# Kernel tuning notes

Hardware: AMD Instinct MI355X
Metric: run time of the kernel (lower is better)

## Reference

```python
"""Two post-norm (DeepNorm) hybrid decoder layers with parallel head groups.

Each layer reads the residual stream x (B, S, D) and applies ONE combined input
projection. Its output columns are partitioned among three causal token mixers,
and each mixer carries its own SiLU gate path of its own width:
  A) short gated convolution (8 channel groups, 512 ch): B * conv3(C * h)
  B) multi-head latent attention (8 heads, low-rank q / kv, decoupled rotary key)
  C) RWKV-7 time mixing (8 heads x 64, data-dependent decay, DPLR state update)
The gated branch outputs are concatenated (512 + 1024 + 512 = 2048) and sent
through ONE output projection. The residual update is
x <- LayerNorm(alpha * x + out), with alpha = (2*DEPTH)^(1/4).
Inputs:  x (BATCH, SEQ, D_MODEL) float32, positions (BATCH, SEQ) int32, per-layer
         weights stacked on a leading DEPTH axis.
Output:  (BATCH, SEQ, D_MODEL).
"""
import jax, jax.numpy as jnp
from jax import lax

D_MODEL = 2048
BATCH = 2
SEQ = 16384
DEPTH = 2

CONV_DIM = 512
CONV_K = 3
MLA_HEADS = 8
QK_NOPE = 128
QK_ROPE = 64
QK_HEAD = QK_NOPE + QK_ROPE
V_DIM = 128
MLA_DIM = MLA_HEADS * V_DIM
Q_LORA = 512
KV_LORA = 256
ROPE_THETA = 10000.0
Q_BLOCK = 128
RWKV_HEADS = 8
RWKV_N = 64
RWKV_DIM = RWKV_HEADS * RWKV_N
DECAY_LORA = 64
A_LORA = 64
RWKV_SHIFT_SIZES = (RWKV_DIM, DECAY_LORA, RWKV_DIM, RWKV_DIM, A_LORA)
RWKV_SHIFT_DIM = 3 * RWKV_DIM + DECAY_LORA + A_LORA
RWKV_GN_EPS = 64e-5
MIX_DIM = CONV_DIM + MLA_DIM + RWKV_DIM
IN_SIZES = (CONV_DIM, CONV_DIM, CONV_DIM, CONV_DIM,
            Q_LORA, KV_LORA, QK_ROPE, MLA_DIM,
            RWKV_SHIFT_DIM, RWKV_DIM)
IN_TOTAL = sum(IN_SIZES)
LN_EPS = 1e-5
RMS_EPS = 1e-6
DEEPNORM_ALPHA = (2 * DEPTH) ** 0.25
DEEPNORM_BETA = (8 * DEPTH) ** -0.25


def _split(u, sizes):
    idx, acc = [], 0
    for s in sizes[:-1]:
        acc += s
        idx.append(acc)
    return jnp.split(u, idx, axis=-1)


def _layer_norm(x, g, b):
    xf = x.astype(jnp.float32)
    mu = jnp.mean(xf, -1, keepdims=True)
    var = jnp.mean(jnp.square(xf - mu), -1, keepdims=True)
    return ((xf - mu) * lax.rsqrt(var + LN_EPS)).astype(x.dtype) * g + b


def _rms_norm(x, g):
    xf = x.astype(jnp.float32)
    return (xf * lax.rsqrt(jnp.mean(xf * xf, -1, keepdims=True) + RMS_EPS)).astype(x.dtype) * g


def _causal_shift(u, n):
    return jnp.pad(u, ((0, 0), (n, 0), (0, 0)))[:, :u.shape[1]]


def _rope(x, cos, sin):
    x1, x2 = jnp.split(x, 2, axis=-1)
    return jnp.concatenate([x1 * cos - x2 * sin, x2 * cos + x1 * sin], axis=-1)


def _short_conv_branch(b_gate, c_gate, h, gate, conv_w):
    u = c_gate * h
    S = u.shape[1]
    up = jnp.pad(u, ((0, 0), (CONV_K - 1, 0), (0, 0)))
    y = sum(conv_w[j] * up[:, j:j + S] for j in range(CONV_K))
    return b_gate * y * jax.nn.silu(gate)


def _causal_block_attention(q, k, v):
    B, S, H, D = q.shape
    n_blk = S // Q_BLOCK
    scale = D ** -0.5
    q_blocks = q.reshape(B, n_blk, Q_BLOCK, H, D).transpose(1, 0, 2, 3, 4)
    k_pos = jnp.arange(S)

    def one_block(args):
        qb, blk = args
        s = jnp.einsum('bqhd,bkhd->bhqk', qb, k, preferred_element_type=jnp.float32) * scale
        q_pos = blk * Q_BLOCK + jnp.arange(Q_BLOCK)
        s = jnp.where(k_pos[None, :] <= q_pos[:, None], s, -jnp.inf)
        p = jax.nn.softmax(s, axis=-1).astype(v.dtype)
        return jnp.einsum('bhqk,bkhd->bqhd', p, v)

    o = lax.map(one_block, (q_blocks, jnp.arange(n_blk)))
    return o.transpose(1, 0, 2, 3, 4).reshape(B, S, H, v.shape[-1])


def _mla_branch(c_q, c_kv, k_pe, gate, q_norm_g, w_uq, kv_norm_g, w_ukv, cos, sin):
    B, S, _ = c_q.shape
    q = (_rms_norm(c_q, q_norm_g) @ w_uq).reshape(B, S, MLA_HEADS, QK_HEAD)
    q_nope, q_pe = q[..., :QK_NOPE], q[..., QK_NOPE:]
    kv = (_rms_norm(c_kv, kv_norm_g) @ w_ukv).reshape(B, S, MLA_HEADS, QK_NOPE + V_DIM)
    k_nope, v = kv[..., :QK_NOPE], kv[..., QK_NOPE:]
    q = jnp.concatenate([q_nope, _rope(q_pe, cos, sin)], axis=-1)
    k_pe = _rope(k_pe[:, :, None, :], cos, sin)
    k = jnp.concatenate([k_nope, jnp.broadcast_to(k_pe, (B, S, MLA_HEADS, QK_ROPE))], axis=-1)
    o = _causal_block_attention(q, k, v)
    return o.reshape(B, S, MLA_DIM) * jax.nn.silu(gate)


def _rwkv7_scan(r, decay, k, v, a_vec, b_vec):
    B, S, H, N = r.shape
    xs = tuple(t.astype(jnp.float32).transpose(1, 0, 2, 3) for t in (r, decay, k, v, a_vec, b_vec))

    def step(state, inp):
        r_t, w_t, k_t, v_t, a_t, b_t = inp
        sa = jnp.einsum('bhvk,bhk->bhv', state, a_t)
        state = (state * w_t[:, :, None, :] + sa[..., None] * b_t[:, :, None, :]
                 + v_t[..., None] * k_t[:, :, None, :])
        return state, jnp.einsum('bhvk,bhk->bhv', state, r_t)

    s0 = jnp.zeros((B, H, N, N), jnp.float32)
    _, y = lax.scan(step, s0, xs)
    return y.transpose(1, 0, 2, 3).astype(r.dtype)


def _rwkv7_branch(shift_cols, gate, mu, w0, w2, a0, a2, k_k, k_a, r_k, gn_g, gn_b):
    B, S, _ = shift_cols.shape
    xs = shift_cols + (_causal_shift(shift_cols, 1) - shift_cols) * mu
    r, wd, k, v, ad = _split(xs, RWKV_SHIFT_SIZES)
    w = -jax.nn.softplus(-(w0 + jnp.tanh(wd) @ w2)) - 0.5
    decay = jnp.exp(-jnp.exp(w.astype(jnp.float32)))
    a = jax.nn.sigmoid(a0 + ad @ a2)
    kk = (k * k_k).reshape(B, S, RWKV_HEADS, RWKV_N).astype(jnp.float32)
    kk = (kk / jnp.maximum(jnp.linalg.norm(kk, axis=-1, keepdims=True), 1e-12)).astype(k.dtype)
    k = k * (1 + (a - 1) * k_a)
    hs = lambda t: t.reshape(B, S, RWKV_HEADS, RWKV_N)
    r, k, v, a, decay = hs(r), hs(k), hs(v), hs(a), hs(decay)
    y = _rwkv7_scan(r, decay, k, v, -kk, kk * a)
    yf = y.astype(jnp.float32)
    ym = jnp.mean(yf, -1, keepdims=True)
    yv = jnp.mean(jnp.square(yf - ym), -1, keepdims=True)
    y = ((yf - ym) * lax.rsqrt(yv + RWKV_GN_EPS)).astype(v.dtype)
    y = y * gn_g.reshape(RWKV_HEADS, RWKV_N) + gn_b.reshape(RWKV_HEADS, RWKV_N)
    y = y + jnp.sum(r * k * r_k, axis=-1, keepdims=True) * v
    return y.reshape(B, S, RWKV_DIM) * jax.nn.silu(gate)


def setup_inputs(seed: int = 0) -> dict:
    key = jax.random.key(seed)
    ks = jax.random.split(key, 24)
    n = lambda i, shape: jax.random.normal(ks[i], shape, jnp.float32)
    L = DEPTH
    x = n(0, (BATCH, SEQ, D_MODEL))
    positions = (jnp.arange(SEQ, dtype=jnp.int32)[None, :]
                 + jax.random.randint(ks[1], (BATCH, 1), 0, 4096, dtype=jnp.int32))
    return {
        "x": x,
        "positions": positions,
        "w_in": n(2, (L, D_MODEL, IN_TOTAL)) * D_MODEL ** -0.5,
        "conv_w": n(3, (L, CONV_K, CONV_DIM)) * CONV_K ** -0.5,
        "q_norm_g": 1.0 + 0.02 * n(4, (L, Q_LORA)),
        "w_uq": n(5, (L, Q_LORA, MLA_HEADS * QK_HEAD)) * Q_LORA ** -0.5,
        "kv_norm_g": 1.0 + 0.02 * n(6, (L, KV_LORA)),
        "w_ukv": n(7, (L, KV_LORA, MLA_HEADS * (QK_NOPE + V_DIM))) * KV_LORA ** -0.5,
        "rwkv_mu": jax.random.uniform(ks[8], (L, RWKV_SHIFT_DIM), jnp.float32),
        "rwkv_w0": 0.3 * n(9, (L, RWKV_DIM)),
        "rwkv_w2": n(10, (L, DECAY_LORA, RWKV_DIM)) * 0.5 * DECAY_LORA ** -0.5,
        "rwkv_a0": 0.3 * n(11, (L, RWKV_DIM)),
        "rwkv_a2": n(12, (L, A_LORA, RWKV_DIM)) * 0.5 * A_LORA ** -0.5,
        "rwkv_k_k": 0.85 + 0.05 * n(13, (L, RWKV_DIM)),
        "rwkv_k_a": 1.0 + 0.05 * n(14, (L, RWKV_DIM)),
        "rwkv_r_k": 0.1 * n(15, (L, RWKV_HEADS, RWKV_N)),
        "rwkv_gn_g": 1.0 + 0.02 * n(16, (L, RWKV_DIM)),
        "rwkv_gn_b": 0.02 * n(17, (L, RWKV_DIM)),
        "w_out": n(18, (L, MIX_DIM, D_MODEL)) * MIX_DIM ** -0.5 * DEEPNORM_BETA,
        "ln_g": 1.0 + 0.02 * n(19, (L, D_MODEL)),
        "ln_b": 0.02 * n(20, (L, D_MODEL)),
    }


def reference(x, positions, w_in, conv_w, q_norm_g, w_uq, kv_norm_g, w_ukv,
              rwkv_mu, rwkv_w0, rwkv_w2, rwkv_a0, rwkv_a2, rwkv_k_k, rwkv_k_a,
              rwkv_r_k, rwkv_gn_g, rwkv_gn_b, w_out, ln_g, ln_b):
    inv_freq = ROPE_THETA ** (-jnp.arange(0, QK_ROPE, 2, dtype=jnp.float32) / QK_ROPE)
    ang = positions.astype(jnp.float32)[..., None] * inv_freq
    cos = jnp.cos(ang)[:, :, None, :].astype(x.dtype)
    sin = jnp.sin(ang)[:, :, None, :].astype(x.dtype)

    for l in range(DEPTH):
        u = x @ w_in[l]
        (cb, cc, ch, cg, cq, ckv, kpe, mg, rcols, rg) = _split(u, IN_SIZES)
        y_conv = _short_conv_branch(cb, cc, ch, cg, conv_w[l])
        y_mla = _mla_branch(cq, ckv, kpe, mg, q_norm_g[l], w_uq[l],
                            kv_norm_g[l], w_ukv[l], cos, sin)
        y_rwkv = _rwkv7_branch(rcols, rg, rwkv_mu[l], rwkv_w0[l], rwkv_w2[l],
                               rwkv_a0[l], rwkv_a2[l], rwkv_k_k[l], rwkv_k_a[l],
                               rwkv_r_k[l], rwkv_gn_g[l], rwkv_gn_b[l])
        mix = jnp.concatenate([y_conv, y_mla, y_rwkv], axis=-1)
        x = _layer_norm(DEEPNORM_ALPHA * x + mix @ w_out[l], ln_g[l], ln_b[l])
    return x
```

## Files before the change

### kernel.hip

```cpp
#include <hip/hip_runtime.h>
#include <hip/hip_cooperative_groups.h>
#include <cstdio>
#include <cstdint>
#include <cmath>
namespace cg = cooperative_groups;

#define LAS __attribute__((address_space(3)))
typedef unsigned short bf16_t;
typedef short bf16x8 __attribute__((ext_vector_type(8)));
typedef short s16x4 __attribute__((ext_vector_type(4)));
typedef float f32x4 __attribute__((ext_vector_type(4)));
typedef float f32x2 __attribute__((ext_vector_type(2)));
typedef float f32x16 __attribute__((ext_vector_type(16)));
typedef unsigned u32x4 __attribute__((ext_vector_type(4)));
typedef unsigned u32x2 __attribute__((ext_vector_type(2)));
typedef __bf16 bf16x2_t __attribute__((ext_vector_type(2)));

constexpr int T = 32768, SEQ = 16384, DM = 2048, NIN = 6080, LDU = 6144, DEPTH = 2;
constexpr int C_CB = 0, C_CC = 512, C_CH = 1024, C_CG = 1536, C_CQ = 2048, C_CKV = 2560, C_KPE = 2816, C_MG = 2880, C_RC = 3904, C_RG = 5568;
constexpr int NHEAD = 8;
constexpr float LN_EPS = 1e-5f, RMS_EPS = 1e-6f, GN_EPS = 64e-5f;
constexpr float ALPHA = 1.4142135623730951f;
constexpr float QSCALE = 0.07216878364870323f * 1.4426950408889634f;

// ... 200 lines not shown
    }
};
struct EpiColScale {
    static constexpr bool PERM = true;
    bf16_t* O; int ldc; const float* cs;
    __device__ __forceinline__ void operator()(const f32x4 (&acc)[2][2][4][2], const Unit& u, int wr, int wc, int fr, int fq) const {
        const int row0 = u.pm * BM + wr * 64 + fr, col0 = u.pn * BM + wc * 32 + 8 * fq;
        f32x4 sv[2][2];
#pragma unroll
        for (int bj = 0; bj < 2; ++bj)
#pragma unroll
            for (int n = 0; n < 2; ++n) sv[bj][n] = *(const f32x4*)(cs + col0 + bj * HALF + 4 * n);
#pragma unroll
        for (int ai = 0; ai < 2; ++ai)
#pragma unroll
            for (int m = 0; m < 4; ++m) { bf16_t* rowp = O + (size_t)(row0 + ai * HALF + m * 16) * ldc + col0;
#pragma unroll
                for (int bj = 0; bj < 2; ++bj) { const f32x4 v0 = acc[ai][bj][m][0] * sv[bj][0], v1 = acc[ai][bj][m][1] * sv[bj][1];
                    u32x4 w; w.x = pk2(v0[0], v0[1]); w.y = pk2(v0[2], v0[3]); w.z = pk2(v1[0], v1[1]); w.w = pk2(v1[2], v1[3]);
                    *(u32x4*)(rowp + bj * HALF) = w; }
                asm volatile("" ::: "memory"); }
    }
};
struct EpiRes {
    static constexpr bool PERM = false;
    float* C; const float* res;
    __device__ __forceinline__ void operator()(const f32x4 (&acc)[2][2][4][2], const Unit& u, int wr, int wc, int fr, int fq) const {
        const int row0 = u.pm * BM + wr * 64 + fr, col0 = u.pn * BM + wc * 32 + 4 * fq;
#pragma unroll
        for (int ai = 0; ai < 2; ++ai)
#pragma unroll
            for (int m = 0; m < 4; ++m) { const size_t ro = (size_t)(row0 + ai * HALF + m * 16) * DM + col0;
#pragma unroll
                for (int bj = 0; bj < 2; ++bj)
#pragma unroll
                    for (int n = 0; n < 2; ++n) { const f32x4 r = *(const f32x4*)(res + ro + bj * HALF + n * 16);
                        *(f32x4*)(C + ro + bj * HALF + n * 16) = r * ALPHA + acc[ai][bj][m][n]; } }
    }
};
}

__device__ __forceinline__ int wmap_col(int kind, int n) {
    if (kind == 0) return n < NIN ? n : -1;
    if (kind == 1) return n;
    if (kind == 2) { const int h = n / 192, c = n % 192; if (c < 128) return n; const int j = (c - 128) >> 1, e = (c - 128) & 1; return h * 192 + 128 + j + 32 * e; }
    if (kind == 3) { const int h = n >> 7, c = n & 127; return h * 256 + c; }
    { const int h = n >> 7, c = n & 127; return h * 256 + 128 + c; }
}
__device__ __forceinline__ void convert_weights(KP p, int l, LAS unsigned char* lds) {
    KP_FENCE(p);
    int tid = threadIdx.x; asm volatile("" : "+v"(tid));
    const int tx = tid & 63, ty = tid >> 6;
    LAS float* tile = (LAS float*)lds;
    const int nK[5] = {32, 32, 8, 4, 4}, nN[5] = {96, 32, 24, 16, 16};
    const int start1 = nK[0] * nN[0], start2 = start1 + nK[1] * nN[1], start3 = start2 + nK[2] * nN[2], start4 = start3 + nK[3] * nN[3], total = start4 + nK[4] * nN[4];
    for (int it = blockIdx.x; it < total; it += gridDim.x) {
        int kind, loc;
        if (it < start1) { kind = 0; loc = it; } else if (it < start2) { kind = 1; loc = it - start1; } else if (it < start3) { kind = 2; loc = it - start2; }
        else if (it < start4) { kind = 3; loc = it - start3; } else { kind = 4; loc = it - start4; }
        const float* src; bf16_t* dst; const float* g = nullptr; int K, Nsrc, nnt;
        if (kind == 0) { src = p->w_in + (size_t)l * DM * NIN; dst = (bf16_t*)(p->ws + WS_WIN); K = 2048; Nsrc = NIN; nnt = 96; }
        else if (kind == 1) { src = p->w_out + (size_t)l * DM * DM; dst = (bf16_t*)(p->ws + WS_WOUT); K = 2048; Nsrc = DM; nnt = 32; }
        else if (kind == 2) { src = p->w_uq + (size_t)l * 512 * 1536; dst = (bf16_t*)(p->ws + WS_WUQ); K = 512; Nsrc = 1536; nnt = 24; g = p->q_norm_g + l * 512; }
        else if (kind == 3) { src = p->w_ukv + (size_t)l * 256 * 2048; dst = (bf16_t*)(p->ws + WS_WUK); K = 256; Nsrc = 2048; nnt = 16; g = p->kv_norm_g + l * 256; }
        else { src = p->w_ukv + (size_t)l * 256 * 2048; dst = (bf16_t*)(p->ws + WS_WUV); K = 256; Nsrc = 2048; nnt = 16; g = p->kv_norm_g + l * 256; }
        const int n0 = (loc % nnt) * 64, k0 = (loc / nnt) * 64;
        const int sc = wmap_col(kind, n0 + tx);
#pragma unroll
        for (int i = 0; i < 8; ++i) { const int k = k0 + ty * 8 + i; float v = 0.f; if (sc >= 0) v = src[(size_t)k * Nsrc + sc]; if (g) v *= g[k]; tile[(ty * 8 + i) * 65 + tx] = v; }
        __syncthreads();
#pragma unroll
        for (int i = 0; i < 8; ++i) { const int n = n0 + ty * 8 + i; dst[(size_t)n * K + k0 + tx] = (bf16_t)f2bf(tile[tx * 65 + ty * 8 + i]); }
        __syncthreads();
    }
}

__device__ __forceinline__ void phase_p0(KP p, LAS unsigned char* lds) {
    KP_FENCE(p);
    const int tid = threadIdx.x;
    if (blockIdx.x == 0 && tid < 64) ((unsigned*)(p->ws + WS_CTL))[tid] = 0u;
    convert_weights(p, 0, lds);
    bf16_t* xb = (bf16_t*)(p->ws + WS_XB);
    const size_t n4 = (size_t)T * DM / 4;
    for (size_t i = (size_t)blockIdx.x * 512 + tid; i < n4; i += (size_t)gridDim.x * 512) {
        const f32x4 v = *(const f32x4*)(p->x + i * 4); u32x2 w; w.x = pk2(v[0], v[1]); w.y = pk2(v[2], v[3]); *(u32x2*)(xb + i * 4) = w; }
    float* cosT = (float*)(p->ws + WS_COS); float* sinT = (float*)(p->ws + WS_SIN);
    for (int i = blockIdx.x * 512 + tid; i < T * 32; i += gridDim.x * 512) {
        const int t = i >> 5, j = i & 31;
        const float ang = (float)p->pos[t] * p->inv_freq[j];
        double rev = (double)ang * 0.15915494309189535; rev -= rint(rev);
        cosT[i] = __builtin_amdgcn_cosf((float)rev); sinT[i] = __builtin_amdgcn_sinf((float)rev);
    }
}

__device__ __forceinline__ void phase_prep(KP p, int l, LAS unsigned char* lds) {
    KP_FENCE(p);
    int tid = threadIdx.x; asm volatile("" : "+v"(tid));
    const int lane = tid & 63, wave = tid >> 6, c = tid;
    const bf16_t* U = (const bf16_t*)(p->ws + WS_U);
    bf16_t* MIX = (bf16_t*)(p->ws + WS_MIX); bf16_t* KPEB = (bf16_t*)(p->ws + WS_KPE); bf16_t* SCAN = (bf16_t*)(p->ws + WS_SCAN);
    float* SC2 = (float*)(p->ws + WS_SC2); float* RSQ = (float*)(p->ws + WS_RS); float* RSKV = RSQ + T;
    const float* cosT = (const float*)(p->ws + WS_COS); const float* sinT = (const float*)(p->ws + WS_SIN);
    LAS float* sth = (LAS float*)lds;
    LAS float* spart = (LAS float*)(lds + 4096);
    float w2r[64], a2r[64];
#pragma unroll
    for (int j = 0; j < 64; ++j) { w2r[j] = p->w2[(size_t)l * 64 * 512 + j * 512 + c]; a2r[j] = p->a2[(size_t)l * 64 * 512 + j * 512 + c]; }
    const float* mu = p->mu + l * 1664;
    const float mu_r = mu[c], mu_k = mu[576 + c], mu_v = mu[1088 + c];
    const float w0c = p->w0[l * 512 + c], a0c = p->a0[l * 512 + c], kkc = p->k_k[l * 512 + c], kac = p->k_a[l * 512 + c], rkc = p->r_k[l * 512 + c];
    const float cw0 = p->conv_w[(l * 3 + 0) * 512 + c], cw1 = p->conv_w[(l * 3 + 1) * 512 + c], cw2 = p->conv_w[(l * 3 + 2) * 512 + c];
    for (int tile = blockIdx.x; tile < T / 128; tile += gridDim.x) {
        const int t0 = tile * 128; const bool first = (t0 % SEQ) == 0;
        float pr = 0.f, pk = 0.f, pv = 0.f, pu1 = 0.f, pu2 = 0.f;
        if (!first) { const bf16_t* up = U + (size_t)(t0 - 1) * LDU; pr = bf2f(up[C_RC + c]); pk = bf2f(up[C_RC + 576 + c]); pv = bf2f(up[C_RC + 1088 + c]);
            pu1 = bf2f(up[C_CC + c]) * bf2f(up[C_CH + c]); const bf16_t* up2 = up - LDU; pu2 = bf2f(up2[C_CC + c]) * bf2f(up2[C_CH + c]); }
        for (int sb = 0; sb < 16; ++sb) {
            const int tb = t0 + sb * 8;
#pragma unroll
            for (int i = 0; i < 2; ++i) { const int idx = tid + 512 * i, tok = idx >> 7, jj = idx & 127; const int t = tb + tok;
                const int cr = (jj < 64) ? (512 + jj) : (1600 + jj - 64);
                const float cur = bf2f(U[(size_t)t * LDU + C_RC + cr]); const float prev = (t % SEQ) == 0 ? 0.f : bf2f(U[(size_t)(t - 1) * LDU + C_RC + cr]);
                float xv = cur + (prev - cur) * mu[cr];
                if (jj < 64) { const float e = __expf(2.f * xv); xv = 1.f - 2.f / (e + 1.f); }
                sth[tok * 128 + jj] = xv; }
            if (tid < 256) { const int tok = tid >> 5, j = tid & 31, t = tb + tok; const bf16_t* ur = U + (size_t)t * LDU + C_KPE;
                const float x1 = bf2f(ur[j]), x2 = bf2f(ur[32 + j]), cs = cosT[t * 32 + j], sn = sinT[t * 32 + j];
                *(unsigned*)(KPEB + (size_t)t * 64 + 2 * j) = pk2(x1 * cs - x2 * sn, x2 * cs + x1 * sn); }
            __syncthreads();
#pragma unroll 2
            for (int tok = 0; tok < 8; ++tok) {
                const int t = tb + tok; const bf16_t* ur = U + (size_t)t * LDU;
                const float ur_ = bf2f(ur[C_RC + c]), uk_ = bf2f(ur[C_RC + 576 + c]), uv_ = bf2f(ur[C_RC + 1088 + c]);
                const float cb = bf2f(ur[C_CB + c]), cc = bf2f(ur[C_CC + c]), ch = bf2f(ur[C_CH + c]), cgt = bf2f(ur[C_CG + c]);
                const float cq = bf2f(ur[C_CQ + c]); const float ckv = (c < 256) ? bf2f(ur[C_CKV + c]) : 0.f;
                const float uc = cc * ch; const float yc = cw0 * pu2 + cw1 * pu1 + cw2 * uc; pu2 = pu1; pu1 = uc;
                MIX[(size_t)t * DM + c] = (bf16_t)f2bf(cb * yc * silu_f(cgt));
                const float sq = wave_sum(cq * cq), skv = wave_sum(ckv * ckv);
                if (lane == 0) { spart[(sb * 8 + tok) * 12 + wave] = sq; if (wave < 4) spart[(sb * 8 + tok) * 12 + 8 + wave] = skv; }
                const float r = ur_ + (pr - ur_) * mu_r, k = uk_ + (pk - uk_) * mu_k, v = uv_ + (pv - uv_) * mu_v; pr = ur_; pk = uk_; pv = uv_;
                float zw = w0c, za = a0c;
#pragma unroll
                for (int j4 = 0; j4 < 16; ++j4) { const f32x4 th = *(const LAS f32x4*)(sth + tok * 128 + j4 * 4), ad = *(const LAS f32x4*)(sth + tok * 128 + 64 + j4 * 4);
                    zw += th[0] * w2r[j4 * 4] + th[1] * w2r[j4 * 4 + 1] + th[2] * w2r[j4 * 4 + 2] + th[3] * w2r[j4 * 4 + 3];
                    za += ad[0] * a2r[j4 * 4] + ad[1] * a2r[j4 * 4 + 1] + ad[2] * a2r[j4 * 4 + 2] + ad[3] * a2r[j4 * 4 + 3]; }
                const float sp = fmaxf(-zw, 0.f) + __logf(1.f + __expf(-fabsf(zw)));
                const float wlog = -sp - 0.5f; const float dec = __expf(-__expf(wlog));
                const float asig = 1.f / (1.f + __expf(-za));
                const float kkr = k * kkc; const float nrm = sqrtf(wave_sum(kkr * kkr)); const float kk = kkr / fmaxf(nrm, 1e-12f);
                const float k2 = k * (1.f + (asig - 1.f) * kac);
                const float av = -kk, bv = kk * asig;
                const float br = wave_sum(bv * r), kr = wave_sum(k2 * r), rkb = wave_sum(r * k2 * rkc);
                bf16_t* so = SCAN + ((size_t)t * 8 + wave) * 384 + lane;
                *(unsigned*)(so + lane) = pk2(av, dec * r);
                so[128] = (bf16_t)f2bf(dec); so[192] = (bf16_t)f2bf(bv); so[256] = (bf16_t)f2bf(k2); so[320] = (bf16_t)f2bf(v);
                if (lane == 0) { f32x4 o4 = {br, kr, rkb, 0.f}; *(f32x4*)(SC2 + ((size_t)t * 8 + wave) * 4) = o4; }
            }
            __syncthreads();
        }
        if (tid < 128) { float sq = 0.f, skv = 0.f;
#pragma unroll
            for (int w = 0; w < 8; ++w) sq += spart[tid * 12 + w];
#pragma unroll
            for (int w = 0; w < 4; ++w) skv += spart[tid * 12 + 8 + w];
            RSQ[t0 + tid] = rsqrtf(sq * (1.f / 512.f) + RMS_EPS); RSKV[t0 + tid] = rsqrtf(skv * (1.f / 256.f) + RMS_EPS); }
        __syncthreads();
    }
}

namespace att {
constexpr int KROW = 400, VROW = 136, KT_BYTES = 64 * KROW, VT_BYTES = 128 * VROW, BUF_BYTES = KT_BYTES + VT_BYTES;
__device__ __forceinline__ void unit(KP p, int bh, int qb, LAS unsigned char* lds) {
    KP_FENCE(p);
    int tid = threadIdx.x; asm volatile("" : "+v"(tid));
    const int lane = tid & 63, w = __builtin_amdgcn_readfirstlane(tid >> 6), ql = lane & 31, hi = lane >> 5;
    const int b = bh >> 3, h = bh & 7, q0 = qb * 256;
    const bf16_t* Q = (const bf16_t*)(p->ws + WS_Q); const bf16_t* KN = (const bf16_t*)(p->ws + WS_KN); const bf16_t* KPEB = (const bf16_t*)(p->ws + WS_KPE);
    const bf16_t* VT = (const bf16_t*)(p->ws + WS_VT); const bf16_t* U = (const bf16_t*)(p->ws + WS_U); bf16_t* MIX = (bf16_t*)(p->ws + WS_MIX);
    const int qpos = q0 + 32 * w + ql; const size_t tq = (size_t)b * SEQ + qpos;
    bf16x8 qf[12];
    { const bf16_t* qp = Q + tq * 1536 + h * 192 + 8 * hi;
#pragma unroll
      for (int ks = 0; ks < 12; ++ks) qf[ks] = *(const bf16x8*)(qp + 16 * ks); }
    f32x16 o[4];
#pragma unroll
    for (int d = 0; d < 4; ++d)
#pragma unroll
        for (int i = 0; i < 16; ++i) o[d][i] = 0.f;
    float mrow = -1e30f, lsum = 0.f;
    const int nj = 4 * (qb + 1);
    const bf16_t* ksrc[3]; int kdst[3];
#pragma unroll
    for (int i = 0; i < 3; ++i) { const int idx = tid + 512 * i, key = idx / 24, cc = idx % 24; const size_t tk = (size_t)b * SEQ + key;
        ksrc[i] = (cc < 16) ? (KN + tk * 1024 + h * 128 + 8 * cc) : (KPEB + tk * 64 + 8 * (cc - 16)); kdst[i] = key * KROW + 16 * cc; }
    const int kstride[3] = {(tid % 24 < 16) ? 1024 : 64, ((tid + 512) % 24 < 16) ? 1024 : 64, ((tid + 1024) % 24 < 16) ? 1024 : 64};
    const bf16_t* vsrc[2]; int vdst[2];
#pragma unroll
    for (int i = 0; i < 2; ++i) { const int idx = tid + 512 * i, dv = idx >> 3, chn = idx & 7; vsrc[i] = VT + (size_t)(h * 128 + dv) * T + (size_t)b * SEQ + 8 * chn; vdst[i] = KT_BYTES + dv * VROW + 16 * chn; }
    u32x4 kreg[3], vreg[2];
#define ATT_GLOAD(j) do { _Pragma("unroll") for (int i = 0; i < 3; ++i) kreg[i] = *(const u32x4*)(ksrc[i] + (size_t)(j) * 64 * kstride[i]); \
                          _Pragma("unroll") for (int i = 0; i < 2; ++i) vreg[i] = *(const u32x4*)(vsrc[i] + (size_t)(j) * 64); } while (0)
#define ATT_LSTORE(bufo) do { _Pragma("unroll") for (int i = 0; i < 3; ++i) *(LAS u32x4*)(lds + (bufo) + kdst[i]) = kreg[i]; \
                              _Pragma("unroll") for (int i = 0; i < 2; ++i) { u32x2 lo = {vreg[i].x, vreg[i].y}, hi2 = {vreg[i].z, vreg[i].w}; \
                                  *(LAS u32x2*)(lds + (bufo) + vdst[i]) = lo; *(LAS u32x2*)(lds + (bufo) + vdst[i] + 8) = hi2; } } while (0)
    ATT_GLOAD(0); ATT_LSTORE(0);
    __syncthreads();
    for (int j = 0; j < nj; ++j) {
        const int cur = (j & 1) * BUF_BYTES, nxt = BUF_BYTES - cur;
        if (j + 1 < nj) ATT_GLOAD(j + 1);
        const int kt0 = 64 * j;
        if (kt0 <= q0 + 32 * w + 31) {
            f32x16 st0, st1;
#pragma unroll
            for (int i = 0; i < 16; ++i) { st0[i] = 0.f; st1[i] = 0.f; }
            const LAS unsigned char* kb = lds + cur + ql * KROW + 16 * hi;
#pragma unroll
            for (int ks = 0; ks < 12; ++ks) {
                const bf16x8 k0 = *(const LAS bf16x8*)(kb + 32 * ks), k1 = *(const LAS bf16x8*)(kb + 32 * KROW + 32 * ks);
                st0 = __builtin_amdgcn_mfma_f32_32x32x16_bf16(k0, qf[ks], st0, 0, 0, 0);
                st1 = __builtin_amdgcn_mfma_f32_32x32x16_bf16(k1, qf[ks], st1, 0, 0, 0);
            }
            if (kt0 + 63 > q0 + 32 * w) {
#pragma unroll
                for (int i = 0; i < 16; ++i) { const int key = kt0 + 8 * (i >> 2) + 4 * hi + (i & 3); if (key > qpos) st0[i] = -1e30f; if (key + 32 > qpos) st1[i] = -1e30f; }
            }
            float mx = fmaxf(st0[0], st1[0]);
#pragma unroll
            for (int i = 1; i < 16; ++i) mx = fmaxf(mx, fmaxf(st0[i], st1[i]));
            mx = fmaxf(mx, __shfl_xor(mx, 32));
            const float mnew = fmaxf(mrow, mx); const float alpha = __builtin_amdgcn_exp2f(mrow - mnew); mrow = mnew;
            float ps = 0.f;
#pragma unroll
            for (int i = 0; i < 16; ++i) { st0[i] = __builtin_amdgcn_exp2f(st0[i] - mnew); st1[i] = __builtin_amdgcn_exp2f(st1[i] - mnew); ps += st0[i] + st1[i]; }
            lsum = lsum * alpha + ps;
#pragma unroll
            for (int d = 0; d < 4; ++d)
#pragma unroll
                for (int i = 0; i < 16; ++i) o[d][i] *= alpha;
            bf16x8 pf[4];
#pragma unroll
            for (int s2 = 0; s2 < 4; ++s2) { u32x4 pw;
                if (s2 < 2) { pw.x = pk2(st0[8 * s2 + 0], st0[8 * s2 + 1]); pw.y = pk2(st0[8 * s2 + 2], st0[8 * s2 + 3]); pw.z = pk2(st0[8 * s2 + 4], st0[8 * s2 + 5]); pw.w = pk2(st0[8 * s2 + 6], st0[8 * s2 + 7]); }
// ... 65 lines not shown
            const LAS unsigned char* ib = lds + OFF_IN + (c & 1) * IN_BYTES;
            const LAS unsigned char* pa = ib + kq * 32;
            const LAS unsigned char* pw = ib + 512 + kq * 16;
            const LAS unsigned char* pv = ib + (320 + 32 * half + rl0) * 4;
            const LAS unsigned char* sb = lds + OFF_SC2 + (c & 1) * CT * 8;
            LAS unsigned char* yb = lds + OFF_Y + (c & 1) * Y_BYTES + rl0 * 4;
            f32x4 aw01 = *(const LAS f32x4*)(pa), aw23 = *(const LAS f32x4*)(pa + 16), w4 = *(const LAS f32x4*)(pw), b4 = *(const LAS f32x4*)(pw + 256), k4 = *(const LAS f32x4*)(pw + 512);
            f32x2 v2 = *(const LAS f32x2*)(pv), bk = *(const LAS f32x2*)(sb);
            for (int blk = 0; blk < CT / 16; ++blk) {
                float yk0 = 0.f, yk1 = 0.f;
#pragma unroll
                for (int j = 0; j < 16; ++j) {
                    const int tok = blk * 16 + j, tn = (tok + 1 < CT) ? tok + 1 : tok;
                    const f32x4 naw01 = *(const LAS f32x4*)(pa + tn * 1536), naw23 = *(const LAS f32x4*)(pa + tn * 1536 + 16), nw4 = *(const LAS f32x4*)(pw + tn * 1536),
                                nb4 = *(const LAS f32x4*)(pw + tn * 1536 + 256), nk4 = *(const LAS f32x4*)(pw + tn * 1536 + 512);
                    const f32x2 nv2 = *(const LAS f32x2*)(pv + tn * 1536), nbk = *(const LAS f32x2*)(sb + tn * 8);
                    const f32x2 a0 = {aw01[0], aw01[1]}, a1 = {aw01[2], aw01[3]}, a2 = {aw23[0], aw23[1]}, a3 = {aw23[2], aw23[3]};
                    f32x2 pq0 = a0 * s0[0] + a1 * s0[1] + a2 * s0[2] + a3 * s0[3];
                    f32x2 pq1 = a0 * s1[0] + a1 * s1[1] + a2 * s1[2] + a3 * s1[3];
                    const f32x4 e0 = s0 * w4 + k4 * v2[0], e1 = s1 * w4 + k4 * v2[1];
                    float p0 = pq0[0], q0 = pq0[1], p1 = pq1[0], q1 = pq1[1];
                    asm volatile("s_nop 1\n\t"
                        "v_add_f32_dpp %0, %0, %0 quad_perm:[1,0,3,2] row_mask:0xf bank_mask:0xf\n\t"
                        "v_add_f32_dpp %1, %1, %1 quad_perm:[1,0,3,2] row_mask:0xf bank_mask:0xf\n\t"
                        "v_add_f32_dpp %2, %2, %2 quad_perm:[1,0,3,2] row_mask:0xf bank_mask:0xf\n\t"
                        "v_add_f32_dpp %3, %3, %3 quad_perm:[1,0,3,2] row_mask:0xf bank_mask:0xf\n\t"
                        "v_add_f32_dpp %0, %0, %0 quad_perm:[2,3,0,1] row_mask:0xf bank_mask:0xf\n\t"
                        "v_add_f32_dpp %1, %1, %1 quad_perm:[2,3,0,1] row_mask:0xf bank_mask:0xf\n\t"
                        "v_add_f32_dpp %2, %2, %2 quad_perm:[2,3,0,1] row_mask:0xf bank_mask:0xf\n\t"
                        "v_add_f32_dpp %3, %3, %3 quad_perm:[2,3,0,1] row_mask:0xf bank_mask:0xf\n\t"
                        "v_add_f32_dpp %0, %0, %0 row_half_mirror row_mask:0xf bank_mask:0xf\n\t"
                        "v_add_f32_dpp %1, %1, %1 row_half_mirror row_mask:0xf bank_mask:0xf\n\t"
                        "v_add_f32_dpp %2, %2, %2 row_half_mirror row_mask:0xf bank_mask:0xf\n\t"
                        "v_add_f32_dpp %3, %3, %3 row_half_mirror row_mask:0xf bank_mask:0xf\n\t"
                        "v_add_f32_dpp %0, %0, %0 row_mirror row_mask:0xf bank_mask:0xf\n\t"
                        "v_add_f32_dpp %1, %1, %1 row_mirror row_mask:0xf bank_mask:0xf\n\t"
                        "v_add_f32_dpp %2, %2, %2 row_mirror row_mask:0xf bank_mask:0xf\n\t"
                        "v_add_f32_dpp %3, %3, %3 row_mirror row_mask:0xf bank_mask:0xf\n\t"
                        "s_nop 1"
                        : "+v"(p0), "+v"(q0), "+v"(p1), "+v"(q1));
                    s0 = e0 + b4 * p0; s1 = e1 + b4 * p1;
                    const float y0 = q0 + p0 * bk[0] + v2[0] * bk[1], y1 = q1 + p1 * bk[0] + v2[1] * bk[1];
                    const bool mine = (kq == j);
                    yk0 = mine ? y0 : yk0; yk1 = mine ? y1 : yk1;
                    aw01 = naw01; aw23 = naw23; w4 = nw4; b4 = nb4; k4 = nk4; v2 = nv2; bk = nbk;
                }
                { f32x2 yy = {yk0, yk1}; *(LAS f32x2*)(yb + (blk * 16 + kq) * 128) = yy; }
            }
        }
        __syncthreads();
    }
    if (stager) SC_YOUT(nch - 1);
#undef SC_GLOAD
#undef SC_LSTORE
#undef SC_YOUT
    __syncthreads();
}
}

constexpr int N_SCAN_WG = 32, N_ATT_UNITS = 1024;
__device__ __forceinline__ void phase_mix(KP p, int l, LAS unsigned char* lds) {
    KP_FENCE(p);
    if ((PH & 256) && (int)blockIdx.x < N_SCAN_WG) { scan::run(p, blockIdx.x, lds); if (DUP & 8) scan::run(p, blockIdx.x, lds); }
    LAS int* qword = (LAS int*)(lds + LDS_MISC);
    for (int rep = 0; rep < ((DUP & 16) ? 2 : 1); ++rep) {
    unsigned* ctr = (unsigned*)(p->ws + WS_CTL) + l + 2 * rep;
    for (;;) {
        if (threadIdx.x == 0) *qword = (int)atomicAdd(ctr, 1u);
        __syncthreads();
        const int n = *qword;
        __syncthreads();
        if (n >= N_ATT_UNITS) break;
        if (PH & 512) att::unit(p, n & 15, 63 - (n >> 4), lds);
    }
    }
}

__device__ __forceinline__ void phase_gn(KP p, int l) {
    KP_FENCE(p);
    int tid = threadIdx.x; asm volatile("" : "+v"(tid));
    const int lane = tid & 63, wave = tid >> 6, c = tid;
    bf16_t* MIX = (bf16_t*)(p->ws + WS_MIX); const bf16_t* U = (const bf16_t*)(p->ws + WS_U); const bf16_t* SCAN = (const bf16_t*)(p->ws + WS_SCAN); const float* SC2 = (const float*)(p->ws + WS_SC2);
    const float g = p->gn_g[l * 512 + c], bta = p->gn_b[l * 512 + c];
    for (int t = blockIdx.x; t < T; t += gridDim.x) {
        const float y = bf2f(MIX[(size_t)t * DM + 1536 + c]);
        const float v = bf2f(SCAN[((size_t)t * 8 + wave) * 384 + 320 + lane]);
        const float rkb = SC2[((size_t)t * 8 + wave) * 4 + 2];
        const float gate = bf2f(U[(size_t)t * LDU + C_RG + c]);
        const float mean = wave_sum(y) * (1.f / 64.f); const float d = y - mean; const float var = wave_sum(d * d) * (1.f / 64.f);
        const float yn = d * rsqrtf(var + GN_EPS) * g + bta + rkb * v;
        MIX[(size_t)t * DM + 1536 + c] = (bf16_t)f2bf(yn * silu_f(gate));
    }
}

__device__ __forceinline__ void phase_ln(KP p, int l, bool write_xb) {
    KP_FENCE(p);
    int tid = threadIdx.x; asm volatile("" : "+v"(tid));
    const int lane = tid & 63, wave = tid >> 6;
    bf16_t* xb = (bf16_t*)(p->ws + WS_XB);
    f32x4 g[8], bb[8];
#pragma unroll
    for (int i = 0; i < 8; ++i) { g[i] = *(const f32x4*)(p->ln_g + l * DM + (i * 64 + lane) * 4); bb[i] = *(const f32x4*)(p->ln_b + l * DM + (i * 64 + lane) * 4); }
    for (int row = blockIdx.x * 8 + wave; row < T; row += gridDim.x * 8) {
        float* rp = p->out + (size_t)row * DM;
        f32x4 v[8]; float s = 0.f;
#pragma unroll
        for (int i = 0; i < 8; ++i) { v[i] = *(const f32x4*)(rp + (i * 64 + lane) * 4); s += v[i][0] + v[i][1] + v[i][2] + v[i][3]; }
        const float mean = wave_sum(s) * (1.f / DM);
        float q = 0.f;
#pragma unroll
        for (int i = 0; i < 8; ++i) { v[i] = v[i] - mean; q += v[i][0] * v[i][0] + v[i][1] * v[i][1] + v[i][2] * v[i][2] + v[i][3] * v[i][3]; }
        const float rstd = rsqrtf(wave_sum(q) * (1.f / DM) + LN_EPS);
#pragma unroll
        for (int i = 0; i < 8; ++i) { const f32x4 y = v[i] * rstd * g[i] + bb[i]; *(f32x4*)(rp + (i * 64 + lane) * 4) = y;
            if (write_xb) { u32x2 wv; wv.x = pk2(y[0], y[1]); wv.y = pk2(y[2], y[3]); *(u32x2*)(xb + (size_t)row * DM + (i * 64 + lane) * 4) = wv; } }
    }
}

#define PHASE_FENCE() do { __builtin_amdgcn_sched_barrier(0); asm volatile("" ::: "memory"); __syncthreads(); __builtin_amdgcn_sched_barrier(0); } while (0)
__global__ void __launch_bounds__(512, 2) fwd_megakernel(Params p_in) {
    KP p = (KP)__builtin_amdgcn_kernarg_segment_ptr();
    extern __shared__ __attribute__((aligned(16))) unsigned char smem[];
    LAS unsigned char* lds = (LAS unsigned char*)smem;
    cg::grid_group grid = cg::this_grid();
    const int G = gridDim.x;
    bf16_t* U = (bf16_t*)(p->ws + WS_U); bf16_t* XB = (bf16_t*)(p->ws + WS_XB); bf16_t* MIX = (bf16_t*)(p->ws + WS_MIX);
    float* RSQ = (float*)(p->ws + WS_RS); float* RSKV = RSQ + T;

    if (PH & 1) phase_p0(p, lds);
    grid.sync();
    for (int l = 0; l < DEPTH; ++l) {
        for (int rep = 0; rep < ((DUP & 1) ? 2 : 1); ++rep)
        if (PH & 2) { pg8::Gemm g{XB, (const bf16_t*)(p->ws + WS_WIN), T, LDU, DM, DM, DM}; pg8::StaticOrder S; S.init(T, LDU, G, (int)blockIdx.x);
          pg8::EpiU E{U, LDU}; pg8::gemm_phase(lds, g, S, E); }
        grid.sync();
        for (int rep = 0; rep < ((DUP & 2) ? 2 : 1); ++rep)
        if (PH & 4) phase_prep(p, l, lds);
        grid.sync();
        PHASE_FENCE();
        if (PH & 8) { pg8::Gemm g{U + C_CQ, (const bf16_t*)(p->ws + WS_WUQ), T, 1536, 512, LDU, 512}; pg8::StaticOrder S; S.init(T, 1536, G, (int)blockIdx.x);
          pg8::EpiQ E{(bf16_t*)(p->ws + WS_Q), RSQ, (const float*)(p->ws + WS_COS), (const float*)(p->ws + WS_SIN)}; pg8::gemm_phase(lds, g, S, E); }
        PHASE_FENCE();
        if (PH & 1024) { pg8::Gemm g{U + C_CKV, (const bf16_t*)(p->ws + WS_WUK), T, 1024, 256, LDU, 256}; pg8::StaticOrder S; S.init(T, 1024, G, (int)blockIdx.x);
          pg8::EpiRowScale E{(bf16_t*)(p->ws + WS_KN), 1024, RSKV, 1.f}; pg8::gemm_phase(lds, g, S, E); }
        PHASE_FENCE();
        if (PH & 2048) { pg8::Gemm g{(const bf16_t*)(p->ws + WS_WUV), U + C_CKV, 1024, T, 256, 256, LDU}; pg8::StaticOrder S; S.init(1024, T, G, (int)blockIdx.x);
          pg8::EpiColScale E{(bf16_t*)(p->ws + WS_VT), T, RSKV}; pg8::gemm_phase(lds, g, S, E); }
        grid.sync();
        if (PH & 16) phase_mix(p, l, lds);
        grid.sync();
        if (PH & 32) phase_gn(p, l);
        grid.sync();
        if (PH & 64) { pg8::Gemm g{MIX, (const bf16_t*)(p->ws + WS_WOUT), T, DM, DM, DM, DM}; pg8::StaticOrder S; S.init(T, DM, G, (int)blockIdx.x);
          pg8::EpiRes E{p->out, l == 0 ? p->x : p->out}; pg8::gemm_phase(lds, g, S, E); }
        grid.sync();
        if (PH & 128) phase_ln(p, l, l + 1 < DEPTH);
        if (l + 1 < DEPTH) { if (PH & 1) convert_weights(p, l + 1, lds); grid.sync(); }
    }
}

extern "C" void kernel_launch(void* const* d_in, const int* in_sizes, int n_in, void* d_out, int out_size, void* d_ws, size_t ws_size, hipStream_t stream) {
    static int grid = 0;
    if (grid == 0) {
        if (n_in != 21 || ws_size < WS_END) { fprintf(stderr, "kernel_launch: unexpected n_in %d or ws_size %zu (need %zu)\n", n_in, ws_size, (size_t)WS_END); grid = -1; return; }
        int dev = 0, cus = 0, per_cu = 0;
        hipGetDevice(&dev); hipDeviceGetAttribute(&cus, hipDeviceAttributeMultiprocessorCount, dev);
        if (hipFuncSetAttribute((const void*)fwd_megakernel, hipFuncAttributeMaxDynamicSharedMemorySize, LDS_BYTES) != hipSuccess) { fprintf(stderr, "kernel_launch: hipFuncSetAttribute failed\n"); grid = -1; return; }
        if (hipOccupancyMaxActiveBlocksPerMultiprocessor(&per_cu, (const void*)fwd_megakernel, 512, LDS_BYTES) != hipSuccess || per_cu < 1) { fprintf(stderr, "kernel_launch: occupancy query gave %d\n", per_cu); per_cu = 1; }
        (void)hipGetLastError();
        grid = cus * per_cu;
    }
    if (grid < 0) return;
    Params p{};
    p.x = (const float*)d_in[0]; p.pos = (const int*)d_in[1]; p.w_in = (const float*)d_in[2]; p.conv_w = (const float*)d_in[3]; p.q_norm_g = (const float*)d_in[4];
    p.w_uq = (const float*)d_in[5]; p.kv_norm_g = (const float*)d_in[6]; p.w_ukv = (const float*)d_in[7]; p.mu = (const float*)d_in[8]; p.w0 = (const float*)d_in[9];
    p.w2 = (const float*)d_in[10]; p.a0 = (const float*)d_in[11]; p.a2 = (const float*)d_in[12]; p.k_k = (const float*)d_in[13]; p.k_a = (const float*)d_in[14];
    p.r_k = (const float*)d_in[15]; p.gn_g = (const float*)d_in[16]; p.gn_b = (const float*)d_in[17]; p.w_out = (const float*)d_in[18]; p.ln_g = (const float*)d_in[19]; p.ln_b = (const float*)d_in[20];
    p.out = (float*)d_out; p.ws = (unsigned char*)d_ws;
    for (int j = 0; j < 32; ++j) p.inv_freq[j] = (float)pow(10000.0, -(double)(2 * j) / 64.0);
    void* args[] = {&p};
    hipError_t e = hipLaunchCooperativeKernel((const void*)fwd_megakernel, dim3(grid), dim3(512), args, LDS_BYTES, stream);
    if (e != hipSuccess) fprintf(stderr, "cooperative launch failed: %s (grid %d)\n", hipGetErrorString(e), grid);
}
```

Before: 9.857 ms.

## Software-pipeline global loads in prep, groupnorm, layernorm and x-conversion phases

Adds latency hiding to several memory-bound phases of the megakernel. The prep phase double-buffers the LDS token-shift staging so the next sub-block's loads overlap the current compute, batches raw U reads for four tokens, and defers the rotary key store. The group-norm phase batches eight tokens' loads before computing, and the layernorm phase prefetches the next row. The bf16 conversion of x issues eight loads before its stores. The cost is higher register pressure, which could hurt occupancy in a 512-thread, 2-block launch bound, plus twice the LDS for the staging buffer.

```diff
diff --git a/kernel.hip b/kernel.hip
--- a/kernel.hip
+++ b/kernel.hip
@@ -306,8 +306,13 @@
     convert_weights(p, 0, lds);
     bf16_t* xb = (bf16_t*)(p->ws + WS_XB);
     const size_t n4 = (size_t)T * DM / 4;
-    for (size_t i = (size_t)blockIdx.x * 512 + tid; i < n4; i += (size_t)gridDim.x * 512) {
-        const f32x4 v = *(const f32x4*)(p->x + i * 4); u32x2 w; w.x = pk2(v[0], v[1]); w.y = pk2(v[2], v[3]); *(u32x2*)(xb + i * 4) = w; }
+    const size_t xstr = (size_t)gridDim.x * 512;
+    for (size_t i0 = (size_t)blockIdx.x * 512 + tid; i0 < n4; i0 += xstr * 8) {
+        f32x4 v[8];
+#pragma unroll
+        for (int k = 0; k < 8; ++k) v[k] = *(const f32x4*)(p->x + (i0 + k * xstr) * 4);
+#pragma unroll
+        for (int k = 0; k < 8; ++k) { u32x2 w; w.x = pk2(v[k][0], v[k][1]); w.y = pk2(v[k][2], v[k][3]); *(u32x2*)(xb + (i0 + k * xstr) * 4) = w; } }
     float* cosT = (float*)(p->ws + WS_COS); float* sinT = (float*)(p->ws + WS_SIN);
     for (int i = blockIdx.x * 512 + tid; i < T * 32; i += gridDim.x * 512) {
         const int t = i >> 5, j = i & 31;
@@ -326,7 +331,7 @@
     float* SC2 = (float*)(p->ws + WS_SC2); float* RSQ = (float*)(p->ws + WS_RS); float* RSKV = RSQ + T;
     const float* cosT = (const float*)(p->ws + WS_COS); const float* sinT = (const float*)(p->ws + WS_SIN);
     LAS float* sth = (LAS float*)lds;
-    LAS float* spart = (LAS float*)(lds + 4096);
+    LAS float* spart = (LAS float*)(lds + 8192);
     float w2r[64], a2r[64];
 #pragma unroll
     for (int j = 0; j < 64; ++j) { w2r[j] = p->w2[(size_t)l * 64 * 512 + j * 512 + c]; a2r[j] = p->a2[(size_t)l * 64 * 512 + j * 512 + c]; }
@@ -339,49 +344,61 @@
         float pr = 0.f, pk = 0.f, pv = 0.f, pu1 = 0.f, pu2 = 0.f;
         if (!first) { const bf16_t* up = U + (size_t)(t0 - 1) * LDU; pr = bf2f(up[C_RC + c]); pk = bf2f(up[C_RC + 576 + c]); pv = bf2f(up[C_RC + 1088 + c]);
             pu1 = bf2f(up[C_CC + c]) * bf2f(up[C_CH + c]); const bf16_t* up2 = up - LDU; pu2 = bf2f(up2[C_CC + c]) * bf2f(up2[C_CH + c]); }
+        const int s_tok0 = tid >> 7, s_jj = tid & 127, s_cr = (s_jj < 64) ? (512 + s_jj) : (1600 + s_jj - 64); const float s_mu = mu[s_cr];
+        unsigned short sc_[2], sp_[2];
+#define PREP_STAGE_LOAD(tb_) do { _Pragma("unroll") for (int i = 0; i < 2; ++i) { const int t = (tb_) + s_tok0 + 4 * i; \
+            sc_[i] = U[(size_t)t * LDU + C_RC + s_cr]; sp_[i] = (t % SEQ) == 0 ? (unsigned short)0 : U[(size_t)(t - 1) * LDU + C_RC + s_cr]; } } while (0)
+#define PREP_STAGE_STORE(buf_) do { _Pragma("unroll") for (int i = 0; i < 2; ++i) { const float cur = bf2f(sc_[i]), prev = bf2f(sp_[i]); float xv = cur + (prev - cur) * s_mu; \
+            if (s_jj < 64) { const float e = __expf(2.f * xv); xv = 1.f - 2.f / (e + 1.f); } sth[(buf_) * 1024 + (s_tok0 + 4 * i) * 128 + s_jj] = xv; } } while (0)
+        PREP_STAGE_LOAD(t0); PREP_STAGE_STORE(0);
+        __syncthreads();
         for (int sb = 0; sb < 16; ++sb) {
-            const int tb = t0 + sb * 8;
-#pragma unroll
-            for (int i = 0; i < 2; ++i) { const int idx = tid + 512 * i, tok = idx >> 7, jj = idx & 127; const int t = tb + tok;
-                const int cr = (jj < 64) ? (512 + jj) : (1600 + jj - 64);
-                const float cur = bf2f(U[(size_t)t * LDU + C_RC + cr]); const float prev = (t % SEQ) == 0 ? 0.f : bf2f(U[(size_t)(t - 1) * LDU + C_RC + cr]);
-                float xv = cur + (prev - cur) * mu[cr];
-                if (jj < 64) { const float e = __expf(2.f * xv); xv = 1.f - 2.f / (e + 1.f); }
-                sth[tok * 128 + jj] = xv; }
-            if (tid < 256) { const int tok = tid >> 5, j = tid & 31, t = tb + tok; const bf16_t* ur = U + (size_t)t * LDU + C_KPE;
-                const float x1 = bf2f(ur[j]), x2 = bf2f(ur[32 + j]), cs = cosT[t * 32 + j], sn = sinT[t * 32 + j];
-                *(unsigned*)(KPEB + (size_t)t * 64 + 2 * j) = pk2(x1 * cs - x2 * sn, x2 * cs + x1 * sn); }
-            __syncthreads();
-#pragma unroll 2
-            for (int tok = 0; tok < 8; ++tok) {
-                const int t = tb + tok; const bf16_t* ur = U + (size_t)t * LDU;
-                const float ur_ = bf2f(ur[C_RC + c]), uk_ = bf2f(ur[C_RC + 576 + c]), uv_ = bf2f(ur[C_RC + 1088 + c]);
-                const float cb = bf2f(ur[C_CB + c]), cc = bf2f(ur[C_CC + c]), ch = bf2f(ur[C_CH + c]), cgt = bf2f(ur[C_CG + c]);
-                const float cq = bf2f(ur[C_CQ + c]); const float ckv = (c < 256) ? bf2f(ur[C_CKV + c]) : 0.f;
-                const float uc = cc * ch; const float yc = cw0 * pu2 + cw1 * pu1 + cw2 * uc; pu2 = pu1; pu1 = uc;
-                MIX[(size_t)t * DM + c] = (bf16_t)f2bf(cb * yc * silu_f(cgt));
-                const float sq = wave_sum(cq * cq), skv = wave_sum(ckv * ckv);
-                if (lane == 0) { spart[(sb * 8 + tok) * 12 + wave] = sq; if (wave < 4) spart[(sb * 8 + tok) * 12 + 8 + wave] = skv; }
-                const float r = ur_ + (pr - ur_) * mu_r, k = uk_ + (pk - uk_) * mu_k, v = uv_ + (pv - uv_) * mu_v; pr = ur_; pk = uk_; pv = uv_;
-                float zw = w0c, za = a0c;
-#pragma unroll
-                for (int j4 = 0; j4 < 16; ++j4) { const f32x4 th = *(const LAS f32x4*)(sth + tok * 128 + j4 * 4), ad = *(const LAS f32x4*)(sth + tok * 128 + 64 + j4 * 4);
-                    zw += th[0] * w2r[j4 * 4] + th[1] * w2r[j4 * 4 + 1] + th[2] * w2r[j4 * 4 + 2] + th[3] * w2r[j4 * 4 + 3];
-                    za += ad[0] * a2r[j4 * 4] + ad[1] * a2r[j4 * 4 + 1] + ad[2] * a2r[j4 * 4 + 2] + ad[3] * a2r[j4 * 4 + 3]; }
-                const float sp = fmaxf(-zw, 0.f) + __logf(1.f + __expf(-fabsf(zw)));
-                const float wlog = -sp - 0.5f; const float dec = __expf(-__expf(wlog));
-                const float asig = 1.f / (1.f + __expf(-za));
-                const float kkr = k * kkc; const float nrm = sqrtf(wave_sum(kkr * kkr)); const float kk = kkr / fmaxf(nrm, 1e-12f);
-                const float k2 = k * (1.f + (asig - 1.f) * kac);
-                const float av = -kk, bv = kk * asig;
-                const float br = wave_sum(bv * r), kr = wave_sum(k2 * r), rkb = wave_sum(r * k2 * rkc);
-                bf16_t* so = SCAN + ((size_t)t * 8 + wave) * 384 + lane;
-                *(unsigned*)(so + lane) = pk2(av, dec * r);
-                so[128] = (bf16_t)f2bf(dec); so[192] = (bf16_t)f2bf(bv); so[256] = (bf16_t)f2bf(k2); so[320] = (bf16_t)f2bf(v);
-                if (lane == 0) { f32x4 o4 = {br, kr, rkb, 0.f}; *(f32x4*)(SC2 + ((size_t)t * 8 + wave) * 4) = o4; }
+            const int tb = t0 + sb * 8; const LAS float* sthb = sth + (sb & 1) * 1024;
+            if (sb + 1 < 16) PREP_STAGE_LOAD(tb + 8);
+            unsigned short kx1 = 0, kx2 = 0; float kcs = 0.f, ksn = 0.f;
+            if (tid < 256) { const int tok = tid >> 5, j = tid & 31, t = tb + tok; const bf16_t* ur = U + (size_t)t * LDU + C_KPE; kx1 = ur[j]; kx2 = ur[32 + j]; kcs = cosT[t * 32 + j]; ksn = sinT[t * 32 + j]; }
+            for (int g4 = 0; g4 < 2; ++g4) {
+                unsigned short raw[4][9];
+#pragma unroll
+                for (int i = 0; i < 4; ++i) { const bf16_t* ur = U + (size_t)(tb + g4 * 4 + i) * LDU;
+                    raw[i][0] = ur[C_RC + c]; raw[i][1] = ur[C_RC + 576 + c]; raw[i][2] = ur[C_RC + 1088 + c]; raw[i][3] = ur[C_CB + c]; raw[i][4] = ur[C_CC + c]; raw[i][5] = ur[C_CH + c];
+                    raw[i][6] = ur[C_CG + c]; raw[i][7] = ur[C_CQ + c]; raw[i][8] = (c < 256) ? ur[C_CKV + c] : (unsigned short)0; }
+#pragma unroll
+                for (int i = 0; i < 4; ++i) {
+                    const int tok = g4 * 4 + i, t = tb + tok;
+                    const float ur_ = bf2f(raw[i][0]), uk_ = bf2f(raw[i][1]), uv_ = bf2f(raw[i][2]);
+                    const float cb = bf2f(raw[i][3]), cc = bf2f(raw[i][4]), ch = bf2f(raw[i][5]), cgt = bf2f(raw[i][6]);
+                    const float cq = bf2f(raw[i][7]); const float ckv = bf2f(raw[i][8]);
+                    const float uc = cc * ch; const float yc = cw0 * pu2 + cw1 * pu1 + cw2 * uc; pu2 = pu1; pu1 = uc;
+                    MIX[(size_t)t * DM + c] = (bf16_t)f2bf(cb * yc * silu_f(cgt));
+                    const float sq = wave_sum(cq * cq), skv = wave_sum(ckv * ckv);
+                    if (lane == 0) { spart[(sb * 8 + tok) * 12 + wave] = sq; if (wave < 4) spart[(sb * 8 + tok) * 12 + 8 + wave] = skv; }
+                    const float r = ur_ + (pr - ur_) * mu_r, k = uk_ + (pk - uk_) * mu_k, v = uv_ + (pv - uv_) * mu_v; pr = ur_; pk = uk_; pv = uv_;
+                    float zw = w0c, za = a0c;
+#pragma unroll
+                    for (int j4 = 0; j4 < 16; ++j4) { const f32x4 th = *(const LAS f32x4*)(sthb + tok * 128 + j4 * 4), ad = *(const LAS f32x4*)(sthb + tok * 128 + 64 + j4 * 4);
+                        zw += th[0] * w2r[j4 * 4] + th[1] * w2r[j4 * 4 + 1] + th[2] * w2r[j4 * 4 + 2] + th[3] * w2r[j4 * 4 + 3];
+                        za += ad[0] * a2r[j4 * 4] + ad[1] * a2r[j4 * 4 + 1] + ad[2] * a2r[j4 * 4 + 2] + ad[3] * a2r[j4 * 4 + 3]; }
+                    const float sp = fmaxf(-zw, 0.f) + __logf(1.f + __expf(-fabsf(zw)));
+                    const float wlog = -sp - 0.5f; const float dec = __expf(-__expf(wlog));
+                    const float asig = 1.f / (1.f + __expf(-za));
+                    const float kkr = k * kkc; const float nrm = sqrtf(wave_sum(kkr * kkr)); const float kk = kkr / fmaxf(nrm, 1e-12f);
+                    const float k2 = k * (1.f + (asig - 1.f) * kac);
+                    const float av = -kk, bv = kk * asig;
+                    const float br = wave_sum(bv * r), kr = wave_sum(k2 * r), rkb = wave_sum(r * k2 * rkc);
+                    bf16_t* so = SCAN + ((size_t)t * 8 + wave) * 384 + lane;
+                    *(unsigned*)(so + lane) = pk2(av, dec * r);
+                    so[128] = (bf16_t)f2bf(dec); so[192] = (bf16_t)f2bf(bv); so[256] = (bf16_t)f2bf(k2); so[320] = (bf16_t)f2bf(v);
+                    if (lane == 0) { f32x4 o4 = {br, kr, rkb, 0.f}; *(f32x4*)(SC2 + ((size_t)t * 8 + wave) * 4) = o4; }
+                }
             }
+            if (tid < 256) { const int tok = tid >> 5, j = tid & 31, t = tb + tok; const float x1 = bf2f(kx1), x2 = bf2f(kx2);
+                *(unsigned*)(KPEB + (size_t)t * 64 + 2 * j) = pk2(x1 * kcs - x2 * ksn, x2 * kcs + x1 * ksn); }
+            if (sb + 1 < 16) PREP_STAGE_STORE((sb + 1) & 1);
             __syncthreads();
         }
+#undef PREP_STAGE_LOAD
+#undef PREP_STAGE_STORE
         if (tid < 128) { float sq = 0.f, skv = 0.f;
 #pragma unroll
             for (int w = 0; w < 8; ++w) sq += spart[tid * 12 + w];
@@ -613,14 +630,15 @@
     const int lane = tid & 63, wave = tid >> 6, c = tid;
     bf16_t* MIX = (bf16_t*)(p->ws + WS_MIX); const bf16_t* U = (const bf16_t*)(p->ws + WS_U); const bf16_t* SCAN = (const bf16_t*)(p->ws + WS_SCAN); const float* SC2 = (const float*)(p->ws + WS_SC2);
     const float g = p->gn_g[l * 512 + c], bta = p->gn_b[l * 512 + c];
-    for (int t = blockIdx.x; t < T; t += gridDim.x) {
-        const float y = bf2f(MIX[(size_t)t * DM + 1536 + c]);
-        const float v = bf2f(SCAN[((size_t)t * 8 + wave) * 384 + 320 + lane]);
-        const float rkb = SC2[((size_t)t * 8 + wave) * 4 + 2];
-        const float gate = bf2f(U[(size_t)t * LDU + C_RG + c]);
-        const float mean = wave_sum(y) * (1.f / 64.f); const float d = y - mean; const float var = wave_sum(d * d) * (1.f / 64.f);
-        const float yn = d * rsqrtf(var + GN_EPS) * g + bta + rkb * v;
-        MIX[(size_t)t * DM + 1536 + c] = (bf16_t)f2bf(yn * silu_f(gate));
+    for (int t0 = blockIdx.x * 8; t0 < T; t0 += gridDim.x * 8) {
+        unsigned short yr[8], vr[8], gr[8]; float rk[8];
+#pragma unroll
+        for (int i = 0; i < 8; ++i) { const size_t t = t0 + i; yr[i] = MIX[t * DM + 1536 + c]; vr[i] = SCAN[(t * 8 + wave) * 384 + 320 + lane]; rk[i] = SC2[(t * 8 + wave) * 4 + 2]; gr[i] = U[t * LDU + C_RG + c]; }
+#pragma unroll
+        for (int i = 0; i < 8; ++i) { const size_t t = t0 + i; const float y = bf2f(yr[i]);
+            const float mean = wave_sum(y) * (1.f / 64.f); const float d = y - mean; const float var = wave_sum(d * d) * (1.f / 64.f);
+            const float yn = d * rsqrtf(var + GN_EPS) * g + bta + rk[i] * bf2f(vr[i]);
+            MIX[t * DM + 1536 + c] = (bf16_t)f2bf(yn * silu_f(bf2f(gr[i]))); }
     }
 }
 
@@ -632,11 +650,20 @@
     f32x4 g[8], bb[8];
 #pragma unroll
     for (int i = 0; i < 8; ++i) { g[i] = *(const f32x4*)(p->ln_g + l * DM + (i * 64 + lane) * 4); bb[i] = *(const f32x4*)(p->ln_b + l * DM + (i * 64 + lane) * 4); }
-    for (int row = blockIdx.x * 8 + wave; row < T; row += gridDim.x * 8) {
+    const int rstr = gridDim.x * 8;
+    int row = blockIdx.x * 8 + wave;
+    f32x4 vn[8];
+#pragma unroll
+    for (int i = 0; i < 8; ++i) vn[i] = *(const f32x4*)(p->out + (size_t)row * DM + (i * 64 + lane) * 4);
+    for (; row < T; row += rstr) {
         float* rp = p->out + (size_t)row * DM;
         f32x4 v[8]; float s = 0.f;
 #pragma unroll
-        for (int i = 0; i < 8; ++i) { v[i] = *(const f32x4*)(rp + (i * 64 + lane) * 4); s += v[i][0] + v[i][1] + v[i][2] + v[i][3]; }
+        for (int i = 0; i < 8; ++i) { v[i] = vn[i]; s += v[i][0] + v[i][1] + v[i][2] + v[i][3]; }
+        if (row + rstr < T) {
+#pragma unroll
+            for (int i = 0; i < 8; ++i) vn[i] = *(const f32x4*)(rp + (size_t)rstr * DM + (i * 64 + lane) * 4);
+        }
         const float mean = wave_sum(s) * (1.f / DM);
         float q = 0.f;
 #pragma unroll
```

Measured after the change: 9.599 ms. 2.6% less time.
